# Optimization experiments

Measured on AMD Instinct MI355X. Metric: run time of the kernel, lower is better.

Reference implementation:

```python
"""One inference step of a hybrid decoder trunk (DEPTH layers) for two request groups sharing weights.

Every layer (pre-RMSNorm, plain residual adds):
  x += 0.5 * SwiGLU_1(rms(x))                                  (macaron half-step FFN)
  x += W_out [ gMLP-chunk-group(rms(x)) ; RG-LRU-group(rms(x)) ]  (parallel head groups)
  x += 0.5 * SwiGLU_2(rms(x))                                  (macaron half-step FFN)
  x += sigmoid(rms(x) @ W_pg) * (p[i] @ W_pp)                  (per-layer input embedding)
final RMSNorm.

Inputs:
  x_prompt   (BATCH, SEQ, D_MODEL)          new sequences, positions 0..SEQ-1
  x_sample   (DEC_BATCH, DEC_SEQ, D_MODEL)  new tokens at positions PAST_LEN..PAST_LEN+DEC_SEQ-1
  state_h    (DEPTH, DEC_BATCH, W_B)        RG-LRU hidden state after PAST_LEN tokens
  state_conv (DEPTH, DEC_BATCH, CONV_W-1, W_B) last CONV_W-1 pre-conv rows of the recurrent branch
  p_prompt   (DEPTH, BATCH, SEQ, PLE_DIM), p_sample (DEPTH, DEC_BATCH, DEC_SEQ, PLE_DIM)
  then the weights (stacked over a leading DEPTH axis).
Outputs (tuple):
  y_prompt          (BATCH, SEQ, D_MODEL)
  y_sample          (DEC_BATCH, DEC_SEQ, D_MODEL)
  state_h_prompt    (DEPTH, BATCH, W_B)
  state_conv_prompt (DEPTH, BATCH, CONV_W-1, W_B)
  state_h_sample    (DEPTH, DEC_BATCH, W_B)
  state_conv_sample (DEPTH, DEC_BATCH, CONV_W-1, W_B)
  chunk_v_sample    (DEPTH, DEC_BATCH, DEC_SEQ, W_A)  normalised v rows of the newly opened chunk
"""
import jax, jax.numpy as jnp
from jax import lax

D_MODEL = 1024
BATCH = 8
SEQ = 2048
DEPTH = 2
DEC_BATCH = 128
DEC_SEQ = 1

MIX_W = D_MODEL
W_A = MIX_W // 2
W_B = MIX_W - W_A
H_A = 8
HD_A = W_A // H_A
H_B = 8
HD_B = W_B // H_B
CHUNK = 128
CONV_W = 4
C_RG = 8.0
D_FF = 2816
PLE_DIM = 256
IN_W = 2 * W_A + 2 * W_B
EPS = 1e-6


def rms_norm(x, g):
    xf = x.astype(jnp.float32)
    y = xf * lax.rsqrt(jnp.mean(xf * xf, axis=-1, keepdims=True) + EPS)
    return (y * g.astype(jnp.float32)).astype(x.dtype)


def layer_norm(x, g, b):
    xf = x.astype(jnp.float32)
    mu = jnp.mean(xf, axis=-1, keepdims=True)
    xc = xf - mu
    y = xc * lax.rsqrt(jnp.mean(xc * xc, axis=-1, keepdims=True) + EPS)
    return (y * g.astype(jnp.float32) + b.astype(jnp.float32)).astype(x.dtype)


def swiglu(x, wg, wu, wd):
    return (jax.nn.silu(x @ wg) * (x @ wu)) @ wd


def chunk_spatial_gate(v, w_s, b_s):
    """Causal chunked position mixing: s_i = sum_{j<=i in chunk} W_s[g,i,j] v_j + b[g,i].
    v: (B, L, W_A), first row at a chunk boundary. Trailing zero rows pad L up to a
    multiple of CHUNK; causality keeps them from affecting real rows."""
    B, L, _ = v.shape
    n = -(-L // CHUNK)
    vp = jnp.pad(v, ((0, 0), (0, n * CHUNK - L), (0, 0)))
    vc = vp.reshape(B, n, CHUNK, H_A, HD_A)
    mask = jnp.tril(jnp.ones((CHUNK, CHUNK), dtype=bool))
    w = jnp.where(mask[None], w_s, jnp.zeros_like(w_s))
    s = jnp.einsum('hij,bnjhd->bnihd', w, vc) + b_s.T[None, None, :, :, None]
    return s.reshape(B, n * CHUNK, W_A)[:, :L]


def causal_conv(x, buf, w, b):
    """Depthwise causal conv. x (B,L,W), buf (B,CONV_W-1,W) preceding rows; w (CONV_W,W)."""
    L = x.shape[1]
    xp = jnp.concatenate([buf.astype(x.dtype), x], axis=1)
    y = b
    for k in range(CONV_W):
        y = y + xp[:, k:k + L] * w[k]
    return y, xp[:, -(CONV_W - 1):]


def block_diag(x, w, b):
    B, L, _ = x.shape
    xh = x.reshape(B, L, H_B, HD_B)
    return jnp.einsum('blhi,hij->blhj', xh, w).reshape(B, L, W_B) + b


def rg_lru(x, h0, w_r, b_r, w_i, b_i, lam):
    """h_t = a_t h_{t-1} + sqrt(1-a_t^2) (i_t x_t), a_t = sigmoid(lam)^(C_RG r_t)."""
    xf = x.astype(jnp.float32)
    r = jax.nn.sigmoid(block_diag(xf, w_r.astype(jnp.float32), b_r.astype(jnp.float32)))
    i = jax.nn.sigmoid(block_diag(xf, w_i.astype(jnp.float32), b_i.astype(jnp.float32)))
    log_a = -C_RG * r * jax.nn.softplus(-lam.astype(jnp.float32))
    a = jnp.exp(log_a)
    u = jnp.sqrt(jnp.maximum(-jnp.expm1(2.0 * log_a), 0.0)) * (i * xf)

    def step(h, inp):
        a_t, u_t = inp
        h = a_t * h + u_t
        return h, h

    hT, hs = lax.scan(step, h0.astype(jnp.float32), (jnp.swapaxes(a, 0, 1), jnp.swapaxes(u, 0, 1)))
    return jnp.swapaxes(hs, 0, 1).astype(x.dtype), hT.astype(h0.dtype)


def hybrid_mix(h, buf, h0, w_in, ln_v_g, ln_v_b, w_s, b_s, conv_w, conv_b,
               w_r, b_r, w_i, b_i, lam, w_out):
    z = h @ w_in
    u = jax.nn.gelu(z[..., :W_A])
    v = layer_norm(jax.nn.gelu(z[..., W_A:2 * W_A]), ln_v_g, ln_v_b)
    xr = z[..., 2 * W_A:2 * W_A + W_B]
    gt = z[..., 2 * W_A + W_B:]
    y_a = u * chunk_spatial_gate(v, w_s, b_s)
    xc, new_buf = causal_conv(xr, buf, conv_w, conv_b)
    yr, hT = rg_lru(xc, h0, w_r, b_r, w_i, b_i, lam)
    y_b = yr * jax.nn.gelu(gt)
    out = jnp.concatenate([y_a, y_b], axis=-1) @ w_out
    return out, v, new_buf, hT


def setup_inputs(seed: int = 0) -> dict:
    key = jax.random.key(seed)
    ks = iter(jax.random.split(key, 48))
    f32 = jnp.float32

    def nrm(shape, scale):
        return jax.random.normal(next(ks), shape, f32) * scale

    def gain(shape):
        return 1.0 + 0.05 * jax.random.normal(next(ks), shape, f32)

    x_prompt = nrm((BATCH, SEQ, D_MODEL), 1.0)
    x_sample = nrm((DEC_BATCH, DEC_SEQ, D_MODEL), 1.0)
    state_h = nrm((DEPTH, DEC_BATCH, W_B), 0.5)
    state_conv = nrm((DEPTH, DEC_BATCH, CONV_W - 1, W_B), 1.0)
    p_prompt = nrm((DEPTH, BATCH, SEQ, PLE_DIM), 1.0)
    p_sample = nrm((DEPTH, DEC_BATCH, DEC_SEQ, PLE_DIM), 1.0)

    u_a = jax.random.uniform(next(ks), (DEPTH, W_B), f32, minval=0.9, maxval=0.999)
    a0 = u_a ** (1.0 / C_RG)
    lam = jnp.log(a0) - jnp.log1p(-a0)

    return {
        "x_prompt": x_prompt, "x_sample": x_sample,
        "state_h": state_h, "state_conv": state_conv,
        "p_prompt": p_prompt, "p_sample": p_sample,
        "n_ffn1": gain((DEPTH, D_MODEL)),
        "w_ffn1_gate": nrm((DEPTH, D_MODEL, D_FF), D_MODEL ** -0.5),
        "w_ffn1_up": nrm((DEPTH, D_MODEL, D_FF), D_MODEL ** -0.5),
        "w_ffn1_down": nrm((DEPTH, D_FF, D_MODEL), D_FF ** -0.5),
        "n_mix": gain((DEPTH, D_MODEL)),
        "w_in": nrm((DEPTH, D_MODEL, IN_W), D_MODEL ** -0.5),
        "ln_v_g": gain((DEPTH, W_A)),
        "ln_v_b": nrm((DEPTH, W_A), 0.02),
        "w_s": nrm((DEPTH, H_A, CHUNK, CHUNK), CHUNK ** -0.5),
        "b_s": gain((DEPTH, H_A, CHUNK)),
        "conv_w": nrm((DEPTH, CONV_W, W_B), CONV_W ** -0.5),
        "conv_b": nrm((DEPTH, W_B), 0.02),
        "w_r": nrm((DEPTH, H_B, HD_B, HD_B), HD_B ** -0.5),
        "b_r": nrm((DEPTH, W_B), 0.02),
        "w_i": nrm((DEPTH, H_B, HD_B, HD_B), HD_B ** -0.5),
        "b_i": nrm((DEPTH, W_B), 0.02),
        "lam": lam,
        "w_out": nrm((DEPTH, MIX_W, D_MODEL), MIX_W ** -0.5),
        "n_ffn2": gain((DEPTH, D_MODEL)),
        "w_ffn2_gate": nrm((DEPTH, D_MODEL, D_FF), D_MODEL ** -0.5),
        "w_ffn2_up": nrm((DEPTH, D_MODEL, D_FF), D_MODEL ** -0.5),
        "w_ffn2_down": nrm((DEPTH, D_FF, D_MODEL), D_FF ** -0.5),
        "n_ple": gain((DEPTH, D_MODEL)),
        "w_ple_gate": nrm((DEPTH, D_MODEL, D_MODEL), D_MODEL ** -0.5),
        "w_ple_proj": nrm((DEPTH, PLE_DIM, D_MODEL), PLE_DIM ** -0.5),
        "n_final": gain((D_MODEL,)),
    }


def reference(x_prompt, x_sample, state_h, state_conv, p_prompt, p_sample,
              n_ffn1, w_ffn1_gate, w_ffn1_up, w_ffn1_down,
              n_mix, w_in, ln_v_g, ln_v_b, w_s, b_s, conv_w, conv_b,
              w_r, b_r, w_i, b_i, lam, w_out,
              n_ffn2, w_ffn2_gate, w_ffn2_up, w_ffn2_down,
              n_ple, w_ple_gate, w_ple_proj, n_final):
    B = x_prompt.shape[0]
    xp, xs = x_prompt, x_sample
    buf_p0 = jnp.zeros((B, CONV_W - 1, W_B), x_prompt.dtype)
    h_p0 = jnp.zeros((B, W_B), state_h.dtype)
    hp_out, cp_out, hs_out, cs_out, vs_out = [], [], [], [], []

    for i in range(DEPTH):
        def layer(x, p, buf, h0):
            x = x + 0.5 * swiglu(rms_norm(x, n_ffn1[i]), w_ffn1_gate[i], w_ffn1_up[i], w_ffn1_down[i])
            mix, v, new_buf, hT = hybrid_mix(
                rms_norm(x, n_mix[i]), buf, h0, w_in[i], ln_v_g[i], ln_v_b[i], w_s[i], b_s[i],
                conv_w[i], conv_b[i], w_r[i], b_r[i], w_i[i], b_i[i], lam[i], w_out[i])
            x = x + mix
            x = x + 0.5 * swiglu(rms_norm(x, n_ffn2[i]), w_ffn2_gate[i], w_ffn2_up[i], w_ffn2_down[i])
            gate = jax.nn.sigmoid(rms_norm(x, n_ple[i]) @ w_ple_gate[i])
            x = x + gate * (p @ w_ple_proj[i])
            return x, v, new_buf, hT

        xp, _, cbuf_p, hT_p = layer(xp, p_prompt[i], buf_p0, h_p0)
        xs, v_s, cbuf_s, hT_s = layer(xs, p_sample[i], state_conv[i], state_h[i])
        hp_out.append(hT_p)
        cp_out.append(cbuf_p)
        hs_out.append(hT_s)
        cs_out.append(cbuf_s)
        vs_out.append(v_s)

    y_prompt = rms_norm(xp, n_final)
    y_sample = rms_norm(xs, n_final)
    state_h_prompt = jnp.stack(hp_out)
    state_conv_prompt = jnp.stack(cp_out)
    state_h_sample = jnp.stack(hs_out)
    state_conv_sample = jnp.stack(cs_out)
    chunk_v_sample = jnp.stack(vs_out)
    return (y_prompt, y_sample, state_h_prompt, state_conv_prompt, state_h_sample, state_conv_sample, chunk_v_sample)
```

## Files before the change

### kernel.hip

```cpp
#include <hip/hip_runtime.h>
#include <hip/hip_cooperative_groups.h>
#include <cstdio>
#include <cstdint>
namespace cg = cooperative_groups;

#ifndef ONE_LAUNCH
#define ONE_LAUNCH 1
#endif

namespace pg8 {
#define PG8_LAS __attribute__((address_space(3)))
typedef unsigned short bf16_t;
typedef short bf16x8 __attribute__((ext_vector_type(8)));
typedef float f32x4 __attribute__((ext_vector_type(4)));
typedef unsigned u32x4 __attribute__((ext_vector_type(4)));
typedef unsigned u32x2 __attribute__((ext_vector_type(2)));
constexpr int BM = 256, BK = 64, HALF = 128, HTB = HALF * BK * 2, STAGE_BYTES = 8 * HTB, NXCD = 8, WGM = 8;

__host__ __device__ __forceinline__ int lds_byte(int r, int c) { const int st = (r >> 4) * 2 + (c >> 5), rr = r & 15, cc = c & 31, ob = rr * 64 + cc * 2; return st * 1024 + (ob ^ (((ob >> 9) & 1) << 5)); }
__host__ __device__ __forceinline__ void stage_rc(int b, int& R, int& C) { const int st = b / 1024, sb = b % 1024, swz = sb ^ (((sb >> 9) & 1) << 5); R = (st >> 1) * 16 + swz / 64; C = (st & 1) * 32 + (swz % 64) / 2; }
__host__ __device__ __forceinline__ int perm32(int rho) { const int n = rho >> 4, i = rho & 15; return 8 * (i >> 2) + 4 * n + (i & 3); }

struct Unit { int pm, pn; };
struct Gemm { const bf16_t* A; const bf16_t* Bt; int M, N, K; };
// ... 293 lines not shown
#endif
}

#define LOCAL_IDS int lane_l = (int)__builtin_amdgcn_mbcnt_hi(~0u, __builtin_amdgcn_mbcnt_lo(~0u, 0u)); asm volatile("" : "+v"(lane_l)); const int lane = lane_l, w = F.wave, tid = w * 64 + lane; (void)tid

#define XB_TMO      128
#define XB_XCNT(j)  (256  + 64 * (j))
#define XB_XSUB(j)  (1280 + 64 * (j))
#define XB_XGEN(j)  (2304 + 64 * (j))
#define XB_TOP      3328
#define XB_TOPGEN   3392
#define XCD_BAR_WORDS 3456
#define XB_SPIN_CAP (1u << 18)
__device__ __forceinline__ unsigned xb_ld(unsigned* p)              { return __hip_atomic_load(p, __ATOMIC_RELAXED, __HIP_MEMORY_SCOPE_AGENT); }
__device__ __forceinline__ unsigned xb_add(unsigned* p, unsigned v) { return __hip_atomic_fetch_add(p, v, __ATOMIC_RELAXED, __HIP_MEMORY_SCOPE_AGENT); }
__device__ __forceinline__ unsigned xb_xcc_id() { return (unsigned)__builtin_amdgcn_s_getreg((3 << 11) | 20) & 0xFu; }
#define XB_SPIN(cond, bar) do { unsigned _sp = 0; while (cond) { __builtin_amdgcn_s_sleep(1); \
    if ((++_sp & 255u) == 0u) { if (xb_ld(&(bar)[XB_TMO])) break; if (_sp > XB_SPIN_CAP) { atomicAdd(&(bar)[XB_TMO], 1u); break; } } } } while (0)
__device__ __forceinline__ void xcd_barrier_complete(unsigned* bar, unsigned x, unsigned G, unsigned& nloc, unsigned& nx) {
    unsigned sum, cnt, mine, sp = 0u;
    for (;;) {
        sum = 0u; cnt = 0u; mine = 0u;
#pragma unroll
        for (unsigned j = 0; j < 16; ++j) { const unsigned c = xb_ld(&bar[XB_XCNT(j)]); sum += c; cnt += (c > 0u) ? 1u : 0u; mine = (j == x) ? c : mine; }
        if (sum == G) break;
        __builtin_amdgcn_s_sleep(1);
        if ((++sp & 255u) == 0u) { if (xb_ld(&bar[XB_TMO])) break; if (sp > XB_SPIN_CAP) { atomicAdd(&bar[XB_TMO], 1u); break; } }
    }
    nloc = mine > 0u ? mine : 1u; nx = cnt > 0u ? cnt : 1u;
}
__device__ __forceinline__ void xcd_barrier(const Frame& F, unsigned* bar) {
    volatile LAS unsigned* st = (volatile LAS unsigned*)(F.lds + 131072 + 64);
    const int lane_b = (int)__builtin_amdgcn_mbcnt_hi(~0u, __builtin_amdgcn_mbcnt_lo(~0u, 0u));
    asm volatile("s_waitcnt vmcnt(0)" ::: "memory");
    __syncthreads();
    if (F.wave == 0 && lane_b == 0) {
        __builtin_amdgcn_s_waitcnt(0);
        const unsigned x = xb_xcc_id();
        unsigned nloc = st[0], nx = st[1];
        if (nloc == 0u) { xcd_barrier_complete(bar, x, (unsigned)F.G, nloc, nx); st[0] = nloc; st[1] = nx; }
        const unsigned old = xb_add(&bar[XB_XSUB(x)], 1u);
        const unsigned gen = old / nloc;
        if (old + 1u == (gen + 1u) * nloc) {
            __builtin_amdgcn_fence(__ATOMIC_RELEASE, "agent");
            asm volatile("s_waitcnt vmcnt(0)" ::: "memory");
            const unsigned og = xb_add(&bar[XB_TOP], 1u);
            const unsigned tg = og / nx;
            if (og + 1u == (tg + 1u) * nx) xb_add(&bar[XB_TOPGEN], 1u);
            else XB_SPIN(xb_ld(&bar[XB_TOPGEN]) == tg, bar);
            __builtin_amdgcn_fence(__ATOMIC_ACQUIRE, "agent");
            xb_add(&bar[XB_XGEN(x)], 1u);
            asm volatile("s_waitcnt vmcnt(0)" ::: "memory");
        } else {
            XB_SPIN(xb_ld(&bar[XB_XGEN(x)]) == gen, bar);
            __builtin_amdgcn_fence(__ATOMIC_ACQUIRE, "agent");
            asm volatile("s_waitcnt vmcnt(0)" ::: "memory");
        }
    }
    __syncthreads();
}
#define LDS_WAIT() asm volatile("s_waitcnt lgkmcnt(0)" ::: "memory")
#define LBAR() do { asm volatile("s_waitcnt lgkmcnt(0)" ::: "memory"); __builtin_amdgcn_s_barrier(); asm volatile("" ::: "memory"); } while (0)

struct TItem { const float* W; const float* gain; bf16_t* WT; int K, N, mode, item; };
__device__ __forceinline__ TItem p0_decode(const Args& a, bf16_t* Wb, int it) {
    constexpr int I_G = (D / 64) * (FF / 32), I_D = (FF / 64) * (D / 32), I_IN = (D / 64) * (INW / 32), I_O = (D / 64) * (D / 32), I_PP = (PLE / 64) * (D / 32);
    constexpr int PER_LAYER = 4 * I_G + 2 * I_D + I_IN + 2 * I_O + I_PP;
    const int l = it / PER_LAYER; int r = it % PER_LAYER; bf16_t* wl = Wb + (size_t)l * LW;
    if (r < I_G) return TItem{a.in[7] + (size_t)l * D * FF, a.in[6] + l * D, wl + OW_GU1, D, FF, 1, r}; r -= I_G;
    if (r < I_G) return TItem{a.in[8] + (size_t)l * D * FF, a.in[6] + l * D, wl + OW_GU1, D, FF, 2, r}; r -= I_G;
    if (r < I_D) return TItem{a.in[9] + (size_t)l * D * FF, nullptr, wl + OW_D1, FF, D, 0, r}; r -= I_D;
    if (r < I_IN) return TItem{a.in[11] + (size_t)l * D * INW, a.in[10] + l * D, wl + OW_IN, D, INW, 0, r}; r -= I_IN;
    if (r < I_O) return TItem{a.in[23] + (size_t)l * D * D, nullptr, wl + OW_OUT, D, D, 0, r}; r -= I_O;
    if (r < I_G) return TItem{a.in[25] + (size_t)l * D * FF, a.in[24] + l * D, wl + OW_GU2, D, FF, 1, r}; r -= I_G;
    if (r < I_G) return TItem{a.in[26] + (size_t)l * D * FF, a.in[24] + l * D, wl + OW_GU2, D, FF, 2, r}; r -= I_G;
    if (r < I_D) return TItem{a.in[27] + (size_t)l * D * FF, nullptr, wl + OW_D2, FF, D, 0, r}; r -= I_D;
    if (r < I_O) return TItem{a.in[29] + (size_t)l * D * D, a.in[28] + l * D, wl + OW_PG, D, D, 0, r}; r -= I_O;
    return TItem{a.in[30] + (size_t)l * PLE * D, nullptr, wl + OW_PP, PLE, D, 0, r};
}
__device__ __forceinline__ void ti_load(const TItem& t, int lane, float (&v)[32], f32x4 (&g)[2]) {
    const int nblk = t.N / 32, kb = t.item / nblk, nb = t.item % nblk, k0 = 64 * kb, n0 = 32 * nb;
    const float* p = t.W + (size_t)(k0 + (lane >> 5)) * t.N + n0 + (lane & 31);
#pragma unroll
    for (int i = 0; i < 32; ++i) v[i] = p[(size_t)(2 * i) * t.N];
    g[0] = (f32x4){1.f, 1.f, 1.f, 1.f}; g[1] = g[0];
    if (t.gain) { const f32x4* gp = (const f32x4*)(t.gain + k0 + 8 * (lane & 7)); g[0] = gp[0]; g[1] = gp[1]; }
}
__device__ __forceinline__ void ti_lds(LAS float* scr, int lane, const float (&v)[32]) {
#pragma unroll
    for (int i = 0; i < 32; ++i) scr[(2 * i + (lane >> 5)) * 33 + (lane & 31)] = v[i];
}
__device__ __forceinline__ void ti_store(const TItem& t, LAS float* scr, int lane, const f32x4 (&g)[2]) {
    const int nblk = t.N / 32, kb = t.item / nblk, nb = t.item % nblk, k0 = 64 * kb, n0 = 32 * nb;
    const int drow0 = t.mode == 0 ? n0 : (256 * (n0 >> 7) + (n0 & 127) + (t.mode == 2 ? 128 : 0));
    const int c = lane & 7;
    float sv[4][8];
#pragma unroll
    for (int j = 0; j < 4; ++j) { const LAS float* sp = scr + (8 * c) * 33 + (lane >> 3) + 8 * j;
#pragma unroll
        for (int e = 0; e < 8; ++e) sv[j][e] = sp[e * 33]; }
#pragma unroll
    for (int j = 0; j < 4; ++j) { const int n = (lane >> 3) + 8 * j;
        u32x4 o; o.x = cvt_pk_bf16(sv[j][0] * g[0].x, sv[j][1] * g[0].y); o.y = cvt_pk_bf16(sv[j][2] * g[0].z, sv[j][3] * g[0].w);
        o.z = cvt_pk_bf16(sv[j][4] * g[1].x, sv[j][5] * g[1].y); o.w = cvt_pk_bf16(sv[j][6] * g[1].z, sv[j][7] * g[1].w);
        *(u32x4*)(t.WT + (size_t)(drow0 + n) * t.K + k0 + 8 * c) = o; }
}

__device__ __forceinline__ void p0_prologue(const Frame& F) {
    const CArgs* ap = kargs(); const Args& a = *ap;
    LOCAL_IDS;
    LAS float* scr = (LAS float*)(F.lds + w * 16384);
    const int gw = F.bid * NWAVES + w, NGW = F.G * NWAVES;
    bf16_t* Wb = (bf16_t*)(a.ws + WS_W);
    constexpr int I_G = (D / 64) * (FF / 32), I_D = (FF / 64) * (D / 32), I_IN = (D / 64) * (INW / 32), I_O = (D / 64) * (D / 32), I_PP = (PLE / 64) * (D / 32);
    constexpr int NIT = DEPTH * (4 * I_G + 2 * I_D + I_IN + 2 * I_O + I_PP);
    if (gw < NIT) {
        int it = gw; TItem cur = p0_decode(a, Wb, it), nxt = cur; float v[32]; f32x4 g[2], g2[2]; ti_load(cur, lane, v, g);
        ti_lds(scr, lane, v);
        LDS_WAIT(); asm volatile("" ::: "memory");
        bool has = it + NGW < NIT; g2[0] = g[0]; g2[1] = g[1];
        if (has) { nxt = p0_decode(a, Wb, it + NGW); ti_load(nxt, lane, v, g2); }
        for (;;) {
            ti_store(cur, scr, lane, g);
            if (!has) break;
            LDS_WAIT(); asm volatile("" ::: "memory");
            ti_lds(scr, lane, v);
            LDS_WAIT(); asm volatile("" ::: "memory");
            cur = nxt; g[0] = g2[0]; g[1] = g2[1]; it += NGW;
            has = it + NGW < NIT;
            if (has) { nxt = p0_decode(a, Wb, it + NGW); ti_load(nxt, lane, v, g2); }
        }
        LDS_WAIT(); asm volatile("" ::: "memory");
    }
    bf16_t* XB = (bf16_t*)(a.ws + WS_Y); float* SSQ = (float*)(a.ws + WS_SSQ2);
    if (gw < MV) {
        int m = gw; f32x4 v[4]; float sq = 0.f; u32x2 wq[4];
#define X_LOAD(mm) do { const f32x4* xr_ = (const f32x4*)((mm) < MPR ? a.in[0] + (size_t)(mm) * D : a.in[1] + (size_t)((mm) - MPR) * D) + lane; \
        _Pragma("unroll") for (int j = 0; j < 4; ++j) v[j] = xr_[64 * j]; } while (0)
#define X_PACK() do { sq = 0.f; _Pragma("unroll") for (int j = 0; j < 4; ++j) { sq += (v[j].x * v[j].x + v[j].y * v[j].y) + (v[j].z * v[j].z + v[j].w * v[j].w); \
        wq[j].x = cvt_pk_bf16(v[j].x, v[j].y); wq[j].y = cvt_pk_bf16(v[j].z, v[j].w); } \
        asm volatile("" : "+v"(wq[0].x), "+v"(wq[0].y), "+v"(wq[1].x), "+v"(wq[1].y), "+v"(wq[2].x), "+v"(wq[2].y), "+v"(wq[3].x), "+v"(wq[3].y), "+v"(sq)); } while (0)
        X_LOAD(m); X_PACK();
        bool has = m + NGW < MV; if (has) X_LOAD(m + NGW);
        for (;;) {
            const float s = wave_sum(sq);
            u32x2* o8 = (u32x2*)(XB + (size_t)m * D) + lane;
#pragma unroll
            for (int j = 0; j < 4; ++j) o8[64 * j] = wq[j];
            if (m < MPR) { if (lane < 16) SSQ[(size_t)m * 16 + lane] = lane == 0 ? s : 0.f; }
            else ((float*)(a.ws + WS_SSQS_B))[(m - MPR) * 64 + lane] = lane == 0 ? s : 0.f;
            if (!has) break;
            m += NGW; X_PACK();
            has = m + NGW < MV; if (has) X_LOAD(m + NGW);
        }
#undef X_LOAD
#undef X_PACK
    }
    bf16_t* PB = (bf16_t*)(a.ws + WS_PB);
    if (gw < DEPTH * MV) {
        int i = gw; f32x4 v; u32x2 wq;
#define P_LOAD(ii) do { const int l_ = (ii) / MV, m_ = (ii) % MV; v = ((const f32x4*)(m_ < MPR ? a.in[4] + ((size_t)l_ * MPR + m_) * PLE : a.in[5] + ((size_t)l_ * MS + (m_ - MPR)) * PLE))[lane]; } while (0)
#define P_PACK() do { wq.x = cvt_pk_bf16(v.x, v.y); wq.y = cvt_pk_bf16(v.z, v.w); asm volatile("" : "+v"(wq.x), "+v"(wq.y)); } while (0)
        P_LOAD(i); P_PACK();
        bool has = i + NGW < DEPTH * MV; if (has) P_LOAD(i + NGW);
        for (;;) {
            ((u32x2*)(PB + ((size_t)(i / MV) * MP + (i % MV)) * PLE))[lane] = wq;
            if (!has) break;
            i += NGW; P_PACK();
            has = i + NGW < DEPTH * MV; if (has) P_LOAD(i + NGW);
        }
#undef P_LOAD
#undef P_PACK
    }
}

__device__ __forceinline__ void rglru_unit(const Frame& F, int l, int unit) {
    const CArgs* ap = kargs(); const Args& a = *ap;
    const int b = unit >> 5, hb = (unit >> 2) & 7, sub = unit & 3;
    LOCAL_IDS; const int fr = lane & 15, fq = lane >> 4;
    LAS bf16_t* XC = (LAS bf16_t*)F.lds;
    LAS float* XCF = (LAS float*)(F.lds + 18432);
    LAS float* SUM = (LAS float*)(F.lds + 18432 + 8192);
    const float* XR = (const float*)(a.ws + WS_HZ + (size_t)MP * WA * 4);
    bf16_t* Y = (bf16_t*)(a.ws + WS_Y);
    const size_t row0 = (size_t)b * SEQ;
    const int chh = hb * 64, ch = chh + sub * 16 + fr;
    const int c4 = (tid & 15) * 4, tk = tid >> 4;
    f32x4 cw[4];
#pragma unroll
    for (int k = 0; k < 4; ++k) cw[k] = *(const f32x4*)(a.in[16] + ((size_t)l * 4 + k) * WB + chh + c4);
    const f32x4 cbias = *(const f32x4*)(a.in[17] + (size_t)l * WB + chh + c4);
    bf16x8 Br[2], Bi[2];
    {
        const float* wrp = a.in[18] + ((size_t)(l * 8 + hb) * 64) * 64 + sub * 16 + fr;
        const float* wip = a.in[20] + ((size_t)(l * 8 + hb) * 64) * 64 + sub * 16 + fr;
#pragma unroll
        for (int ks = 0; ks < 2; ++ks)
#pragma unroll
            for (int e = 0; e < 8; e += 2) {
                const int i0 = 32 * ks + 8 * fq + e;
                const unsigned pr = cvt_pk_bf16(wrp[(size_t)i0 * 64], wrp[(size_t)(i0 + 1) * 64]), pi = cvt_pk_bf16(wip[(size_t)i0 * 64], wip[(size_t)(i0 + 1) * 64]);
                Br[ks][e] = (short)(pr & 0xffffu); Br[ks][e + 1] = (short)(pr >> 16); Bi[ks][e] = (short)(pi & 0xffffu); Bi[ks][e + 1] = (short)(pi >> 16);
            }
    }
    const float br = a.in[19][l * WB + ch], bi = a.in[21][l * WB + ch];
    const float c8 = -8.f * log1pf(expf(-a.in[22][l * WB + ch]));
    const int tg = tid >> 4;
    f32x4 xr[11];
#define RG_LOAD(it_) do { _Pragma("unroll") for (int i2 = 0; i2 < 11; ++i2) { const int tt = 256 * (it_) + 8 * tg - 3 + i2; \
        xr[i2] = tt >= 0 ? *(const f32x4*)(XR + (row0 + tt) * WB + chh + c4) : (f32x4){0.f, 0.f, 0.f, 0.f}; } } while (0)
    LAS bf16_t* XC2 = (LAS bf16_t*)F.lds;
    LAS float* XCF2 = (LAS float*)(F.lds + 73728);
    LAS float* SUM2 = (LAS float*)(F.lds + 73728 + 32768);
#define RG_CONV(P) do { LAS bf16_t* XCw = XC2 + (P) * 18432; LAS float* XCFw = XCF2 + (P) * 4096; \
        _Pragma("unroll") for (int j2 = 0; j2 < 8; ++j2) { f32x4 xc = cbias; \
            _Pragma("unroll") for (int k = 0; k < 4; ++k) xc += xr[j2 + k] * cw[k]; \
            const int tok = 8 * tg + j2; u32x2 pk; pk.x = cvt_pk_bf16(xc[0], xc[1]); pk.y = cvt_pk_bf16(xc[2], xc[3]); \
            *(LAS u32x2*)(XCw + tok * 72 + c4) = pk; if ((c4 >> 4) == sub) *(LAS f32x4*)(XCFw + tok * 16 + (c4 & 15)) = xc; } } while (0)
    RG_LOAD(0);
    float hcar = 0.f;
    LBAR();
    RG_CONV(0);
    RG_LOAD(1);
    LBAR();
    for (int it = 0; it < SEQ / 256; ++it) {
        const LAS bf16_t* XCr = XC2 + (it & 1) * 18432; const LAS float* XCFr = XCF2 + (it & 1) * 4096; LAS float* SUMr = SUM2 + (it & 1) * 256;
        bf16_t* yp = Y + (row0 + 256 * it + 32 * w + 4 * fq) * D + 512 + ch;
        float gt[2][4];
#pragma unroll
        for (int t2 = 0; t2 < 2; ++t2)
#pragma unroll
            for (int j2 = 0; j2 < 4; ++j2) gt[t2][j2] = bf2f(yp[(size_t)(16 * t2 + j2) * D]);
        float Pj[2][4], Hj[2][4], Pl[2], Hl[2], Pe[2], He[2];
#pragma unroll
        for (int t2 = 0; t2 < 2; ++t2) {
            const int trow = 32 * w + 16 * t2;
            const bf16x8 a0 = *(const LAS bf16x8*)(XCr + (trow + fr) * 72 + 8 * fq), a1 = *(const LAS bf16x8*)(XCr + (trow + fr) * 72 + 32 + 8 * fq);
            f32x4 accr = (f32x4){0.f, 0.f, 0.f, 0.f}, acci = (f32x4){0.f, 0.f, 0.f, 0.f};
            accr = __builtin_amdgcn_mfma_f32_16x16x32_bf16(a0, Br[0], accr, 0, 0, 0); accr = __builtin_amdgcn_mfma_f32_16x16x32_bf16(a1, Br[1], accr, 0, 0, 0);
            acci = __builtin_amdgcn_mfma_f32_16x16x32_bf16(a0, Bi[0], acci, 0, 0, 0); acci = __builtin_amdgcn_mfma_f32_16x16x32_bf16(a1, Bi[1], acci, 0, 0, 0);
#pragma unroll
            for (int j2 = 0; j2 < 4; ++j2) {
                const float xcf = XCFr[(trow + 4 * fq + j2) * 16 + fr];
                const float rg = fsig(accr[j2] + br), ig = fsig(acci[j2] + bi);
                const float la = c8 * rg, av = __expf(la), uv = sqrtf(fmaxf(1.f - __expf(2.f * la), 0.f)) * (ig * xcf);
                if (j2 == 0) { Pj[t2][0] = av; Hj[t2][0] = uv; } else { Pj[t2][j2] = av * Pj[t2][j2 - 1]; Hj[t2][j2] = av * Hj[t2][j2 - 1] + uv; }
            }
            Pl[t2] = Pj[t2][3]; Hl[t2] = Hj[t2][3];
        }
#pragma unroll
        for (int t2 = 0; t2 < 2; ++t2) {
            float Pp = __shfl_up(Pl[t2], 16), Hp = __shfl_up(Hl[t2], 16);
            if (fq >= 1) { Hl[t2] = Pl[t2] * Hp + Hl[t2]; Pl[t2] = Pl[t2] * Pp; }
            Pp = __shfl_up(Pl[t2], 32); Hp = __shfl_up(Hl[t2], 32);
            if (fq >= 2) { Hl[t2] = Pl[t2] * Hp + Hl[t2]; Pl[t2] = Pl[t2] * Pp; }
            Pe[t2] = __shfl_up(Pl[t2], 16); He[t2] = __shfl_up(Hl[t2], 16);
            if (fq == 0) { Pe[t2] = 1.f; He[t2] = 0.f; }
        }
        const float P0t = __shfl(Pl[0], 48 + fr), H0t = __shfl(Hl[0], 48 + fr);
        if (fq == 3) { SUMr[(w * 16 + fr) * 2] = Pl[1] * P0t; SUMr[(w * 16 + fr) * 2 + 1] = Pl[1] * H0t + Hl[1]; }
        if (it + 1 < SEQ / 256) { RG_CONV((it & 1) ^ 1); if (it + 2 < SEQ / 256) RG_LOAD(it + 2); }
        LBAR();
        float carry = hcar, cwv = hcar;
#pragma unroll
        for (int w2 = 0; w2 < 8; ++w2) { const float Pw = SUMr[(w2 * 16 + fr) * 2], Hw = SUMr[(w2 * 16 + fr) * 2 + 1]; if (w2 == w) cwv = carry; carry = Pw * carry + Hw; }
        hcar = carry;
        const float c1w = P0t * cwv + H0t;
#pragma unroll
        for (int t2 = 0; t2 < 2; ++t2) {
            const float cl = Pe[t2] * (t2 == 0 ? cwv : c1w) + He[t2];
#pragma unroll
            for (int j2 = 0; j2 < 4; ++j2) { const float h = Pj[t2][j2] * cl + Hj[t2][j2]; yp[(size_t)(16 * t2 + j2) * D] = f2bf(h * gt[t2][j2]); }
        }
    }
#undef RG_CONV
#undef RG_LOAD
    if (w == 0 && fq == 0) a.out[OO_HP + ((size_t)l * NB + b) * WB + ch] = hcar;
    if (tid < 48) { const int k = tid >> 4, c = chh + sub * 16 + (tid & 15);
        a.out[OO_CP + (((size_t)l * NB + b) * 3 + k) * WB + c] = XR[(row0 + SEQ - 3 + k) * WB + c]; }
}

__device__ __forceinline__ void gmlp_units(const Frame& F, int l) {
    const CArgs* ap = kargs(); const Args& a = *ap;
    LOCAL_IDS; const int fr = lane & 15, fq = lane >> 4;
    constexpr int NU = NB * 16 * 8;
    int u = F.bid, ustep = F.G, uend = NU;
    if (F.G == 256) { const int x = F.bid & 7, j = F.bid >> 3; u = x * 128 + (j >> 3) * 8 + (j & 7); ustep = 32; uend = x * 128 + 128; }
    if (u >= uend) return;
    LAS bf16_t* VT = (LAS bf16_t*)F.lds;
    const float* V = (const float*)(a.ws + WS_HZ); const float* VST = (const float*)(a.ws + WS_VST);
    bf16_t* Y = (bf16_t*)(a.ws + WS_Y);
    const int irow = 16 * w + fr, tok = tid >> 2, d0 = (tid & 3) * 16;
    int hc = -1; bf16x8 Wf[4]; f32x4 gq[4], bq[4]; float bs = 0.f;
    f32x4 st, vv[4]; u32x2 uv[4], uvc[4];
#define G_CONST(h_) do { hc = (h_); const float* wsp = a.in[14] + (((size_t)l * 8 + hc) * 128 + irow) * 128; \
        _Pragma("unroll") for (int ks = 0; ks < 4; ++ks) { \
            if (ks <= (w >> 1)) { const int j0 = 32 * ks + 8 * fq; const f32x4 w0 = *(const f32x4*)(wsp + j0), w1 = *(const f32x4*)(wsp + j0 + 4); \
                float e[8] = {w0[0], w0[1], w0[2], w0[3], w1[0], w1[1], w1[2], w1[3]}; \
                _Pragma("unroll") for (int q = 0; q < 8; q += 2) { const unsigned pk = cvt_pk_bf16(j0 + q <= irow ? e[q] : 0.f, j0 + q + 1 <= irow ? e[q + 1] : 0.f); Wf[ks][q] = (short)(pk & 0xffffu); Wf[ks][q + 1] = (short)(pk >> 16); } \
            } else { Wf[ks] = (bf16x8){0, 0, 0, 0, 0, 0, 0, 0}; } } \
        _Pragma("unroll") for (int q = 0; q < 4; ++q) { gq[q] = *(const f32x4*)(a.in[12] + (size_t)l * WA + hc * 64 + 16 * q + (d0 >> 2)); bq[q] = *(const f32x4*)(a.in[13] + (size_t)l * WA + hc * 64 + 16 * q + (d0 >> 2)); } \
        bs = a.in[15][((size_t)l * 8 + hc) * 128 + irow]; } while (0)
#define G_LOAD(uu) do { const int h_ = (uu) & 7; const size_t r0_ = (size_t)((uu) >> 3) * 128, row_ = r0_ + tok; \
        st = *(const f32x4*)(VST + row_ * 16 + (tid & 3) * 4); \
        _Pragma("unroll") for (int q = 0; q < 4; ++q) vv[q] = *(const f32x4*)(V + row_ * WA + h_ * 64 + 16 * q + (d0 >> 2)); \
        const bf16_t* yp_ = Y + (r0_ + irow) * D + h_ * 64 + 4 * fq; \
        _Pragma("unroll") for (int nt = 0; nt < 4; ++nt) uv[nt] = *(const u32x2*)(yp_ + 16 * nt); } while (0)
#define G_LN() do { float s1 = st[0] + st[2], s2 = st[1] + st[3]; \
        s1 += __shfl_xor(s1, 1); s1 += __shfl_xor(s1, 2); s2 += __shfl_xor(s2, 1); s2 += __shfl_xor(s2, 2); \
        const float mean = s1 * (1.f / WA), rstd = rsqrtf(fmaxf(s2 * (1.f / WA) - mean * mean, 0.f) + EPS); \
        _Pragma("unroll") for (int q = 0; q < 4; ++q) { const f32x4 o = (vv[q] - mean) * rstd * gq[q] + bq[q]; \
            _Pragma("unroll") for (int e = 0; e < 4; ++e) VT[(16 * q + (d0 >> 2) + e) * 136 + tok] = f2bf(o[e]); } \
        _Pragma("unroll") for (int nt = 0; nt < 4; ++nt) uvc[nt] = uv[nt]; } while (0)
    G_LOAD(u); G_CONST(u & 7);
    LBAR();
    G_LN();
    bool has = u + ustep < uend; if (has) G_LOAD(u + ustep);
    for (;;) {
        LBAR();
        f32x4 acc[4];
#pragma unroll
        for (int nt = 0; nt < 4; ++nt) acc[nt] = (f32x4){0.f, 0.f, 0.f, 0.f};
#pragma unroll
        for (int ks = 0; ks < 4; ++ks) {
            if (ks <= (w >> 1)) {
#pragma unroll
                for (int nt = 0; nt < 4; ++nt) {
                    const bf16x8 av = *(const LAS bf16x8*)(VT + (16 * nt + fr) * 136 + 32 * ks + 8 * fq);
                    acc[nt] = __builtin_amdgcn_mfma_f32_16x16x32_bf16(av, Wf[ks], acc[nt], 0, 0, 0);
                }
            }
        }
        LBAR();
        bf16_t* yp = Y + ((size_t)(u >> 3) * 128 + irow) * D + (u & 7) * 64 + 4 * fq;
#pragma unroll
        for (int nt = 0; nt < 4; ++nt) {
            const float u0 = bf2f((unsigned short)(uvc[nt].x & 0xffffu)), u1 = bf2f((unsigned short)(uvc[nt].x >> 16)), u2 = bf2f((unsigned short)(uvc[nt].y & 0xffffu)), u3 = bf2f((unsigned short)(uvc[nt].y >> 16));
            u32x2 o; o.x = cvt_pk_bf16(u0 * (acc[nt][0] + bs), u1 * (acc[nt][1] + bs)); o.y = cvt_pk_bf16(u2 * (acc[nt][2] + bs), u3 * (acc[nt][3] + bs));
            *(u32x2*)(yp + 16 * nt) = o;
        }
        if (!has) break;
        u += ustep;
        if ((u & 7) != hc) G_CONST(u & 7);
        G_LN();
        has = u + ustep < uend; if (has) G_LOAD(u + ustep);
    }
#undef G_CONST
#undef G_LOAD
#undef G_LN
}

__device__ __forceinline__ float sum16(float s) { s += __shfl_xor(s, 1); s += __shfl_xor(s, 2); s += __shfl_xor(s, 4); s += __shfl_xor(s, 8); return s; }
__device__ __forceinline__ void sample_mix_unit(const Frame& F, int l, int sb) {
    const CArgs* ap = kargs(); const Args& a = *ap;
    LOCAL_IDS; const int c = tid;
    LAS float* xcs = (LAS float*)F.lds;
    const size_t row = (size_t)MPR + sb;
    const float* V = (const float*)(a.ws + WS_HZ); const float* XR = (const float*)(a.ws + WS_HZ + (size_t)MP * WA * 4); const float* VST = (const float*)(a.ws + WS_VSTS);
// ... 148 lines not shown
            WS_PTRS; pg8::Gemm g{XB, wl + OW_IN, MPR, INW, D}; pg8::StaticOrder S; S.init(MPR, INW, F.G, F.bid);
            EpiWin E{YB, (float*)(ws + WS_HZ), (float*)(ws + WS_HZ + (size_t)MP * WA * 4), (float*)(ws + WS_VST), SSQ};
            stage_rs<2>(F, SSQ, S);
            pg8::gemm_phase<EpiWin, pg8::StaticOrder, true, true>(F.lds, g, S, E, F.wave);
            for (int mu = F.vcu; mu < 512; mu += F.G) mini_win(F, XB, wl + OW_IN, (const float*)(ws + WS_SSQS_A), YB, (float*)(ws + WS_HZ), (float*)(ws + WS_HZ + (size_t)MP * WA * 4), (float*)(ws + WS_VSTS), mu); }
        SEAM(pb + 2);
        if (IN(pb + 3)) {
            {
                const int vcu = (F.G % 8 == 0) ? (F.bid % 8) * (F.G / 8) + F.bid / 8 : F.bid;
                for (int u = vcu; u < NB * 8 * 4; u += F.G) rglru_unit(F, l, u); }
            gmlp_units(F, l);
            for (int u = F.bid; u < MS; u += F.G) sample_mix_unit(F, l, u);
            LBAR(); }
        SEAM(pb + 3);
        if (IN(pb + 4)) {
            WS_PTRS; pg8::Gemm g{YB, wl + OW_OUT, MPR, D, D}; pg8::StaticOrder S; S.init(MPR, D, F.G, F.bid);
            EpiRes<0> E{XB, XB, SSQ, nullptr, nullptr, 1.0f};
            pg8::gemm_phase<EpiRes<0>, pg8::StaticOrder, true, true>(F.lds, g, S, E, F.wave);
            for (int mu = F.vcu; mu < 256; mu += F.G) mini_res<0>(F, YB, D, wl + OW_OUT, XB, XB, (float*)(ws + WS_SSQS_A), 1.0f, nullptr, nullptr, nullptr, mu); }
        SEAM(pb + 4);
        if (IN(pb + 5)) {
            WS_PTRS; pg8::Gemm g{XB, wl + OW_GU2, MPR, 2 * FF, D}; pg8::StaticOrder S; S.init(MPR, 2 * FF, F.G, F.bid); EpiGU E{HB, SSQ};
            stage_rs<6>(F, SSQ, S);
            pg8::gemm_phase<EpiGU, pg8::StaticOrder, true, true>(F.lds, g, S, E, F.wave);
            MINI_GU(XB, wl + OW_GU2, (const float*)(ws + WS_SSQS_A)); }
        SEAM(pb + 5);
        if (IN(pb + 6)) {
            WS_PTRS; pg8::Gemm g{HB, wl + OW_D2, MPR, D, FF}; pg8::StaticOrder S; S.init(MPR, D, F.G, F.bid);
            EpiRes<0> E{XB, XB, SSQ, nullptr, nullptr, 0.5f};
            pg8::gemm_phase<EpiRes<0>, pg8::StaticOrder, true, true>(F.lds, g, S, E, F.wave);
            for (int mu = F.vcu; mu < 256; mu += F.G) mini_res<0>(F, HB, FF, wl + OW_D2, XB, XB, (float*)(ws + WS_SSQS_A), 0.5f, nullptr, nullptr, nullptr, mu); }
        SEAM(pb + 6);
        if (IN(pb + 7)) {
            { WS_PTRS; pg8::Gemm g{(bf16_t*)(ws + WS_PB) + (size_t)l * MP * PLE, wl + OW_PP, MPR, D, PLE}; pg8::StaticOrder S; S.init(MPR, D, F.G, F.bid); EpiBf E{(bf16_t*)(ws + WS_HZ)};
              pg8::gemm_phase<EpiBf, pg8::StaticOrder, true, true>(F.lds, g, S, E, F.wave); }
            { WS_PTRS; pg8::Gemm g{XB, wl + OW_PG, MPR, D, D}; pg8::StaticOrder S; S.init(MPR, D, F.G, F.bid);
              EpiRes<1> E{XB, YB, (float*)(ws + WS_SSQ2), SSQ, (const bf16_t*)(ws + WS_HZ), 1.0f};
              stage_rs<1>(F, SSQ, S);
              pg8::gemm_phase<EpiRes<1>, pg8::StaticOrder, true, true>(F.lds, g, S, E, F.wave);
              for (int mu = F.vcu; mu < 256; mu += F.G) mini_res<1>(F, XB, D, wl + OW_PG, XB, YB, (float*)(ws + WS_SSQS_B), 1.0f, (const float*)(ws + WS_SSQS_A), (bf16_t*)(ws + WS_PB) + (size_t)l * MP * PLE, wl + OW_PP, mu); } }
        SEAM(pb + 7);
    }
#undef IN
#undef SEAM

__global__ void __launch_bounds__(NWAVES * 64, 2) fwd_kernel(Args a_unused) {
    extern __shared__ __attribute__((aligned(16))) unsigned char lds_raw[];
    Frame F;
    F.lds = (LAS unsigned char*)lds_raw;
    F.G = gridDim.x; F.bid = blockIdx.x; F.in = nullptr; F.wave = __builtin_amdgcn_readfirstlane((int)threadIdx.x >> 6);
    F.vcu = (F.G % 8 == 0) ? (F.bid % 8) * (F.G / 8) + F.bid / 8 : F.bid;
    int lo, hi; { const CArgs* ap = kargs(); lo = ap->ph_lo; hi = ap->ph_hi; }
    if (hi - lo > 1) {
        if (threadIdx.x < 2) ((volatile LAS unsigned*)(F.lds + 131072 + 64))[threadIdx.x] = 0u;
        __syncthreads();
        if (threadIdx.x == 0) (void)xb_add(&((unsigned*)(kargs()->ws))[XB_XCNT(xb_xcc_id())], 1u);
    }
#define IN(k) (lo <= (k) && (k) < hi)
#define SEAM(k) do { if (IN(k) && IN((k) + 1)) cg::this_grid().sync(); } while (0)
    if (IN(0)) { p0_prologue(F); }
    SEAM(0);
    layer_phases<0>(F, lo, hi);
    layer_phases<1>(F, lo, hi);
    if (IN(N_PHASES - 1)) {
        const CArgs* ap = kargs(); float* yout = ap->out; const float* SSQ = (const float*)(ap->ws + WS_SSQ2); const float* nf = ap->in[31]; const bf16_t* XF = (const bf16_t*)(ap->ws + WS_Y);
        LOCAL_IDS; const int gw = F.bid * NWAVES + w, NGW = F.G * NWAVES;
        if (gw < MV) {
            int m = gw; u32x2 xq[4]; f32x4 pa; f32x4 gn[4];
#pragma unroll
            for (int j = 0; j < 4; ++j) gn[j] = ((const f32x4*)nf)[lane + 64 * j];
#define F_LOAD(mm) do { pa = (mm) < MPR ? *(const f32x4*)(SSQ + (size_t)(mm) * 16 + (lane & 3) * 4) : *(const f32x4*)((const float*)(ap->ws + WS_SSQS_B) + ((mm) - MPR) * 64 + (lane & 15) * 4); \
            const u32x2* xr_ = (const u32x2*)(XF + (size_t)(mm) * D) + lane; _Pragma("unroll") for (int j = 0; j < 4; ++j) xq[j] = xr_[64 * j]; } while (0)
            f32x4 yv[4];
#define F_COMP(mm) do { float s_ = (pa.x + pa.y) + (pa.z + pa.w); s_ += __shfl_xor(s_, 1); s_ += __shfl_xor(s_, 2); \
            if ((mm) >= MPR) { s_ += __shfl_xor(s_, 4); s_ += __shfl_xor(s_, 8); } \
            const float rs_ = rsqrtf(s_ * (1.f / D) + EPS); \
            _Pragma("unroll") for (int j = 0; j < 4; ++j) yv[j] = unpk4(xq[j]) * rs_ * gn[j]; \
            asm volatile("" : "+v"(yv[0]), "+v"(yv[1]), "+v"(yv[2]), "+v"(yv[3])); } while (0)
            F_LOAD(m); F_COMP(m);
            bool has = m + NGW < MV; if (has) F_LOAD(m + NGW);
            for (;;) {
                f32x4* yo = (f32x4*)(yout + (size_t)m * D) + lane;
#pragma unroll
                for (int j = 0; j < 4; ++j) yo[64 * j] = yv[j];
                if (!has) break;
                m += NGW; F_COMP(m);
                has = m + NGW < MV; if (has) F_LOAD(m + NGW);
            }
#undef F_COMP
#undef F_LOAD
        }
    }
#undef IN
#undef SEAM
#undef WS_PTRS
}

extern "C" void kernel_launch(void* const* d_in, const int* in_sizes, int n_in, void* d_out, int out_size, void* d_ws, size_t ws_size, hipStream_t stream) {
    static int grid = 0;
    if (grid == 0) {
        if (n_in != 32 || (size_t)out_size != OO_END || ws_size < WS_END) { fprintf(stderr, "kernel_launch: unexpected shapes (n_in %d, out %d, ws %zu, need %zu)\n", n_in, out_size, ws_size, (size_t)WS_END); grid = -1; return; }
        int dev = 0, cus = 0, per_cu = 0;
        if (hipGetDevice(&dev) != hipSuccess || hipDeviceGetAttribute(&cus, hipDeviceAttributeMultiprocessorCount, dev) != hipSuccess) { grid = -1; return; }
        if (hipFuncSetAttribute((const void*)fwd_kernel, hipFuncAttributeMaxDynamicSharedMemorySize, LDS_BYTES) != hipSuccess) { fprintf(stderr, "kernel_launch: hipFuncSetAttribute failed\n"); grid = -1; return; }
        if (hipOccupancyMaxActiveBlocksPerMultiprocessor(&per_cu, (const void*)fwd_kernel, NWAVES * 64, LDS_BYTES) != hipSuccess || per_cu < 1) { fprintf(stderr, "kernel_launch: occupancy query says %d\n", per_cu); per_cu = 1; }
        (void)hipGetLastError();
        grid = cus;
    }
    if (grid < 0) return;
    if (hipMemsetAsync(d_ws, 0, 16384, stream) != hipSuccess) { fprintf(stderr, "kernel_launch: memset failed\n"); return; }
    Args a{};
    for (int i = 0; i < 32; ++i) a.in[i] = (const float*)d_in[i];
    a.out = (float*)d_out; a.ws = (unsigned char*)d_ws;
#ifdef PROBE_LIST
    {
        const int plist[] = PROBE_LIST;
        for (unsigned i = 0; i < sizeof(plist) / sizeof(plist[0]); ++i) { a.ph_lo = plist[i]; a.ph_hi = plist[i] + 1; hipLaunchKernelGGL(fwd_kernel, dim3(grid), dim3(NWAVES * 64), LDS_BYTES, stream, a); }
    }
#endif
#if ONE_LAUNCH
    a.ph_lo = 0; a.ph_hi = N_PHASES;
    void* args[] = {&a};
    hipError_t e = hipLaunchCooperativeKernel((const void*)fwd_kernel, dim3(grid), dim3(NWAVES * 64), args, LDS_BYTES, stream);
    if (e != hipSuccess) fprintf(stderr, "cooperative launch failed: %s (grid %d)\n", hipGetErrorString(e), grid);
#else
    for (int p = 0; p < N_PHASES; ++p) {
        a.ph_lo = p; a.ph_hi = p + 1;
        hipLaunchKernelGGL(fwd_kernel, dim3(grid), dim3(NWAVES * 64), LDS_BYTES, stream, a);
    }
#endif
}
```

Measured before the change: 1.661 ms.

## Single-buffer RG-LRU conv staging and use nontemporal weight loads and output stores

```diff
diff --git a/kernel.hip b/kernel.hip
--- a/kernel.hip
+++ b/kernel.hip
@@ -399,7 +399,7 @@
     const int nblk = t.N / 32, kb = t.item / nblk, nb = t.item % nblk, k0 = 64 * kb, n0 = 32 * nb;
     const float* p = t.W + (size_t)(k0 + (lane >> 5)) * t.N + n0 + (lane & 31);
 #pragma unroll
-    for (int i = 0; i < 32; ++i) v[i] = p[(size_t)(2 * i) * t.N];
+    for (int i = 0; i < 32; ++i) v[i] = __builtin_nontemporal_load(p + (size_t)(2 * i) * t.N);
     g[0] = (f32x4){1.f, 1.f, 1.f, 1.f}; g[1] = g[0];
     if (t.gain) { const f32x4* gp = (const f32x4*)(t.gain + k0 + 8 * (lane & 7)); g[0] = gp[0]; g[1] = gp[1]; }
 }
@@ -527,38 +527,41 @@
 #define RG_LOAD(it_) do { _Pragma("unroll") for (int i2 = 0; i2 < 11; ++i2) { const int tt = 256 * (it_) + 8 * tg - 3 + i2; \
         xr[i2] = tt >= 0 ? *(const f32x4*)(XR + (row0 + tt) * WB + chh + c4) : (f32x4){0.f, 0.f, 0.f, 0.f}; } } while (0)
     LAS bf16_t* XC2 = (LAS bf16_t*)F.lds;
-    LAS float* XCF2 = (LAS float*)(F.lds + 73728);
-    LAS float* SUM2 = (LAS float*)(F.lds + 73728 + 32768);
-#define RG_CONV(P) do { LAS bf16_t* XCw = XC2 + (P) * 18432; LAS float* XCFw = XCF2 + (P) * 4096; \
-        _Pragma("unroll") for (int j2 = 0; j2 < 8; ++j2) { f32x4 xc = cbias; \
-            _Pragma("unroll") for (int k = 0; k < 4; ++k) xc += xr[j2 + k] * cw[k]; \
-            const int tok = 8 * tg + j2; u32x2 pk; pk.x = cvt_pk_bf16(xc[0], xc[1]); pk.y = cvt_pk_bf16(xc[2], xc[3]); \
-            *(LAS u32x2*)(XCw + tok * 72 + c4) = pk; if ((c4 >> 4) == sub) *(LAS f32x4*)(XCFw + tok * 16 + (c4 & 15)) = xc; } } while (0)
+    LAS float* XCF2 = (LAS float*)(F.lds + 36864);
+    LAS float* SUM2 = (LAS float*)(F.lds + 36864 + 16384);
     RG_LOAD(0);
     float hcar = 0.f;
     LBAR();
-    RG_CONV(0);
-    RG_LOAD(1);
-    LBAR();
     for (int it = 0; it < SEQ / 256; ++it) {
-        const LAS bf16_t* XCr = XC2 + (it & 1) * 18432; const LAS float* XCFr = XCF2 + (it & 1) * 4096; LAS float* SUMr = SUM2 + (it & 1) * 256;
+#pragma unroll
+        for (int j2 = 0; j2 < 8; ++j2) {
+            f32x4 xc = cbias;
+#pragma unroll
+            for (int k = 0; k < 4; ++k) xc += xr[j2 + k] * cw[k];
+            const int tok = 8 * tg + j2;
+            u32x2 pk; pk.x = cvt_pk_bf16(xc[0], xc[1]); pk.y = cvt_pk_bf16(xc[2], xc[3]);
+            *(LAS u32x2*)(XC2 + tok * 72 + c4) = pk;
+            if ((c4 >> 4) == sub) *(LAS f32x4*)(XCF2 + tok * 16 + (c4 & 15)) = xc;
+        }
+        if (it + 1 < SEQ / 256) RG_LOAD(it + 1);
         bf16_t* yp = Y + (row0 + 256 * it + 32 * w + 4 * fq) * D + 512 + ch;
         float gt[2][4];
 #pragma unroll
         for (int t2 = 0; t2 < 2; ++t2)
 #pragma unroll
             for (int j2 = 0; j2 < 4; ++j2) gt[t2][j2] = bf2f(yp[(size_t)(16 * t2 + j2) * D]);
+        LBAR();
         float Pj[2][4], Hj[2][4], Pl[2], Hl[2], Pe[2], He[2];
 #pragma unroll
         for (int t2 = 0; t2 < 2; ++t2) {
             const int trow = 32 * w + 16 * t2;
-            const bf16x8 a0 = *(const LAS bf16x8*)(XCr + (trow + fr) * 72 + 8 * fq), a1 = *(const LAS bf16x8*)(XCr + (trow + fr) * 72 + 32 + 8 * fq);
+            const bf16x8 a0 = *(const LAS bf16x8*)(XC2 + (trow + fr) * 72 + 8 * fq), a1 = *(const LAS bf16x8*)(XC2 + (trow + fr) * 72 + 32 + 8 * fq);
             f32x4 accr = (f32x4){0.f, 0.f, 0.f, 0.f}, acci = (f32x4){0.f, 0.f, 0.f, 0.f};
             accr = __builtin_amdgcn_mfma_f32_16x16x32_bf16(a0, Br[0], accr, 0, 0, 0); accr = __builtin_amdgcn_mfma_f32_16x16x32_bf16(a1, Br[1], accr, 0, 0, 0);
             acci = __builtin_amdgcn_mfma_f32_16x16x32_bf16(a0, Bi[0], acci, 0, 0, 0); acci = __builtin_amdgcn_mfma_f32_16x16x32_bf16(a1, Bi[1], acci, 0, 0, 0);
 #pragma unroll
             for (int j2 = 0; j2 < 4; ++j2) {
-                const float xcf = XCFr[(trow + 4 * fq + j2) * 16 + fr];
+                const float xcf = XCF2[(trow + 4 * fq + j2) * 16 + fr];
                 const float rg = fsig(accr[j2] + br), ig = fsig(acci[j2] + bi);
                 const float la = c8 * rg, av = __expf(la), uv = sqrtf(fmaxf(1.f - __expf(2.f * la), 0.f)) * (ig * xcf);
                 if (j2 == 0) { Pj[t2][0] = av; Hj[t2][0] = uv; } else { Pj[t2][j2] = av * Pj[t2][j2 - 1]; Hj[t2][j2] = av * Hj[t2][j2 - 1] + uv; }
@@ -575,12 +578,11 @@
             if (fq == 0) { Pe[t2] = 1.f; He[t2] = 0.f; }
         }
         const float P0t = __shfl(Pl[0], 48 + fr), H0t = __shfl(Hl[0], 48 + fr);
-        if (fq == 3) { SUMr[(w * 16 + fr) * 2] = Pl[1] * P0t; SUMr[(w * 16 + fr) * 2 + 1] = Pl[1] * H0t + Hl[1]; }
-        if (it + 1 < SEQ / 256) { RG_CONV((it & 1) ^ 1); if (it + 2 < SEQ / 256) RG_LOAD(it + 2); }
+        if (fq == 3) { SUM2[(w * 16 + fr) * 2] = Pl[1] * P0t; SUM2[(w * 16 + fr) * 2 + 1] = Pl[1] * H0t + Hl[1]; }
         LBAR();
         float carry = hcar, cwv = hcar;
 #pragma unroll
-        for (int w2 = 0; w2 < 8; ++w2) { const float Pw = SUMr[(w2 * 16 + fr) * 2], Hw = SUMr[(w2 * 16 + fr) * 2 + 1]; if (w2 == w) cwv = carry; carry = Pw * carry + Hw; }
+        for (int w2 = 0; w2 < 8; ++w2) { const float Pw = SUM2[(w2 * 16 + fr) * 2], Hw = SUM2[(w2 * 16 + fr) * 2 + 1]; if (w2 == w) cwv = carry; carry = Pw * carry + Hw; }
         hcar = carry;
         const float c1w = P0t * cwv + H0t;
 #pragma unroll
@@ -590,7 +592,6 @@
             for (int j2 = 0; j2 < 4; ++j2) { const float h = Pj[t2][j2] * cl + Hj[t2][j2]; yp[(size_t)(16 * t2 + j2) * D] = f2bf(h * gt[t2][j2]); }
         }
     }
-#undef RG_CONV
 #undef RG_LOAD
     if (w == 0 && fq == 0) a.out[OO_HP + ((size_t)l * NB + b) * WB + ch] = hcar;
     if (tid < 48) { const int k = tid >> 4, c = chh + sub * 16 + (tid & 15);
@@ -905,7 +906,7 @@
             for (;;) {
                 f32x4* yo = (f32x4*)(yout + (size_t)m * D) + lane;
 #pragma unroll
-                for (int j = 0; j < 4; ++j) yo[64 * j] = yv[j];
+                for (int j = 0; j < 4; ++j) __builtin_nontemporal_store(yv[j], yo + 64 * j);
                 if (!has) break;
                 m += NGW; F_COMP(m);
                 has = m + NGW < MV; if (has) F_LOAD(m + NGW);
```

Result: faster. 1.625 ms (-2.2%).
